# Kernel tuning notes

Hardware: AMD Instinct MI355X
Metric: run time of the kernel (lower is better)

Reference implementation:

```python
"""Hybrid diffusion / flow-matching backbone layer (parallel head groups, Hymba style).

Inputs:  x (BATCH, SEQ, D_MODEL) noisy latent tokens on a grid of width GRID_W,
         c (BATCH, D_MODEL) timestep + pooled condition vector,
         ctx (BATCH, CTX_LEN, D_MODEL) context tokens (un-noised prefix, no positions),
         c_ctx (D_MODEL,) learned modulation vector for context tokens, plus all weights.
Output:  (BATCH, SEQ, D_MODEL) latent stream after DEPTH layers and a final RMSNorm.

Per layer (same weights for context and latent tokens):
  macaron half-step SwiGLU FFN -> token mixing [GQA head group | bidirectional mLSTM head group]
  -> macaron half-step SwiGLU FFN, every sub-layer pre-RMSNorm + adaLN (shift, scale, gate).
"""
import jax, jax.numpy as jnp
from jax import lax


D_MODEL = 2048
BATCH = 8
SEQ = 2048
DEPTH = 1

GRID_W = 64
CTX_LEN = 256
HEAD_DIM = 128
MIX_WIDTH = D_MODEL
ATT_HEADS = MIX_WIDTH // 2 // HEAD_DIM
KV_HEADS = ATT_HEADS // 4
GROUP = ATT_HEADS // KV_HEADS
M_HEADS = (MIX_WIDTH - ATT_HEADS * HEAD_DIM) // HEAD_DIM
ATT_Q_W = ATT_HEADS * HEAD_DIM
KV_W = KV_HEADS * HEAD_DIM
M_W = M_HEADS * HEAD_DIM
N_GATES = 4 * M_HEADS
PROJ_WIDTH = ATT_Q_W + 2 * KV_W + 4 * M_W + N_GATES
SPLIT_POINTS = (ATT_Q_W, ATT_Q_W + KV_W, ATT_Q_W + 2 * KV_W, ATT_Q_W + 2 * KV_W + 2 * M_W,
                ATT_Q_W + 2 * KV_W + 3 * M_W, ATT_Q_W + 2 * KV_W + 4 * M_W)
AXIS_DIM = HEAD_DIM // 2
ROPE_THETA = 10000.0
Q_BLOCK = 128
MLSTM_CHUNK = 64
CONV_K = 5
D_FF = 256 * ((8 * D_MODEL // 3 + 255) // 256)
N_MOD = 9
RMS_EPS = 1e-6


def rms_norm(x, g):
    xf = x.astype(jnp.float32)
    y = xf * lax.rsqrt(jnp.mean(xf * xf, axis=-1, keepdims=True) + RMS_EPS)
    return (y * g.astype(jnp.float32)).astype(x.dtype)


def adaln(x, g, mod, i):
    return rms_norm(x, g) * (1 + mod[:, i + 1, None, :]) + mod[:, i, None, :]


def half_step_ffn(x, mod, i, g, w_up, w_down):
    h = adaln(x, g, mod, i)
    a, b = jnp.split(h @ w_up, 2, axis=-1)
    return x + 0.5 * mod[:, i + 2, None, :] * ((jax.nn.silu(a) * b) @ w_down)


def axial_rope_tables(rows):
    row = jnp.repeat(jnp.arange(rows), GRID_W).astype(jnp.float32)
    col = jnp.tile(jnp.arange(GRID_W), rows).astype(jnp.float32)
    inv = jnp.power(ROPE_THETA, -jnp.arange(0, AXIS_DIM, 2, dtype=jnp.float32) / AXIS_DIM)
    ang_r = row[:, None] * inv[None, :]
    ang_c = col[:, None] * inv[None, :]
    return (jnp.cos(ang_r), jnp.sin(ang_r), jnp.cos(ang_c), jnp.sin(ang_c))


def rotate_half(x, cos, sin):
    x1, x2 = jnp.split(x, 2, axis=-1)
    c, s = cos[:, None, :], sin[:, None, :]
    return jnp.concatenate([x1 * c - x2 * s, x2 * c + x1 * s], axis=-1)


def apply_axial_rope(x, rope):
    cr, sr, cc, sc = rope
    xr, xcol = jnp.split(x.astype(jnp.float32), 2, axis=-1)
    return jnp.concatenate([rotate_half(xr, cr, sr), rotate_half(xcol, cc, sc)], axis=-1).astype(x.dtype)


def short_conv(x, w, b):
    y = lax.conv_general_dilated(x, w[:, None, :].astype(x.dtype), window_strides=(1,),
                                 padding=[(CONV_K // 2, CONV_K // 2)],
                                 dimension_numbers=('NWC', 'WIO', 'NWC'),
                                 feature_group_count=x.shape[-1])
    return y + b


def mixer_projections(h, w_in, q_gain, k_gain, conv_w, conv_b, gate_b, rope):
    B, T, _ = h.shape
    aq, ak, av, mqk, mv, mo, gt = jnp.split(h @ w_in, SPLIT_POINTS, axis=-1)
    aq = rms_norm(aq.reshape(B, T, ATT_HEADS, HEAD_DIM), q_gain)
    ak = rms_norm(ak.reshape(B, T, KV_HEADS, HEAD_DIM), k_gain)
    if rope is not None:
        aq = apply_axial_rope(aq, rope)
        ak = apply_axial_rope(ak, rope)
    av = av.reshape(B, T, KV_HEADS, HEAD_DIM)
    mq, mk = jnp.split(jax.nn.silu(short_conv(mqk, conv_w, conv_b)), 2, axis=-1)
    mq = mq.reshape(B, T, M_HEADS, HEAD_DIM)
    mk = mk.reshape(B, T, M_HEADS, HEAD_DIM) * HEAD_DIM ** -0.5
    mv = mv.reshape(B, T, M_HEADS, HEAD_DIM)
    mo = jax.nn.sigmoid(mo)
    gt = (gt.astype(jnp.float32) + gate_b.astype(jnp.float32)).reshape(B, T, 4, M_HEADS)
    ig_f = gt[:, :, 0]
    lf_f = jax.nn.log_sigmoid(gt[:, :, 1])
    ig_b = gt[:, :, 2]
    lf_b = jax.nn.log_sigmoid(gt[:, :, 3])
    return (aq, ak, av), (mq, mk, mv, mo, ig_f, lf_f, ig_b, lf_b)


def attend(q, k, v):
    s = jnp.einsum('bqhgd,bkhd->bhgqk', q, k, preferred_element_type=jnp.float32) * HEAD_DIM ** -0.5
    p = jax.nn.softmax(s, axis=-1).astype(v.dtype)
    return jnp.einsum('bhgqk,bkhd->bqhgd', p, v)


def latent_attention(q, k_all, v_all):
    B, T = q.shape[:2]
    qb = q.reshape(B, T // Q_BLOCK, Q_BLOCK, KV_HEADS, GROUP, HEAD_DIM).swapaxes(0, 1)
    out = lax.map(lambda blk: attend(blk, k_all, v_all), qb)
    return out.swapaxes(0, 1).reshape(B, T, ATT_Q_W)


def mlstm_chunk(carry, inp):
    C0, n0, m0 = carry
    q, k, v, ig, lf = inp
    L = q.shape[2]
    b = jnp.cumsum(lf, axis=-1)
    lower = jnp.tril(jnp.ones((L, L), dtype=bool))
    d_log = jnp.where(lower, b[..., :, None] - b[..., None, :] + ig[..., None, :], -jnp.inf)
    inter = b + m0[..., None]
    m = jnp.maximum(inter, jnp.max(d_log, axis=-1))
    s = jnp.einsum('bhld,bhsd->bhls', q, k) * jnp.exp(d_log - m[..., None])
    a = jnp.exp(inter - m)
    num = jnp.einsum('bhls,bhsd->bhld', s, v) + a[..., None] * jnp.einsum('bhld,bhde->bhle', q, C0)
    den = jnp.abs(jnp.sum(s, axis=-1) + a * jnp.einsum('bhld,bhd->bhl', q, n0))
    h = num / jnp.maximum(den, jnp.exp(-m))[..., None]
    g = b[..., -1:] - b + ig
    total = b[..., -1] + m0
    m_new = jnp.maximum(total, jnp.max(g, axis=-1))
    wg = jnp.exp(g - m_new[..., None])
    decay = jnp.exp(total - m_new)
    C_new = decay[..., None, None] * C0 + jnp.einsum('bhs,bhsd,bhse->bhde', wg, k, v)
    n_new = decay[..., None] * n0 + jnp.einsum('bhs,bhsd->bhd', wg, k)
    return (C_new, n_new, m_new), h


def mlstm_scan(q, k, v, ig, lf, state):
    B, T, H, d = q.shape
    nc = T // MLSTM_CHUNK

    def chunks(a):
        a = a.astype(jnp.float32).reshape((B, nc, MLSTM_CHUNK) + a.shape[2:])
        return jnp.moveaxis(jnp.moveaxis(a, 3, 2), 1, 0)

    state, h = lax.scan(mlstm_chunk, state, (chunks(q), chunks(k), chunks(v), chunks(ig), chunks(lf)))
    h = jnp.moveaxis(jnp.moveaxis(h, 0, 1), 2, 3).reshape(B, T, H, d)
    return h, state


def mlstm_bidir(q, k, v, ig_f, lf_f, ig_b, lf_b, s_f, s_b):
    h_f, s_f = mlstm_scan(q, k, v, ig_f, lf_f, s_f)
    flip = lambda a: jnp.flip(a, axis=1)
    h_b, s_b = mlstm_scan(flip(q), flip(k), flip(v), flip(ig_b), flip(lf_b), s_b)
    return (h_f + flip(h_b)).astype(q.dtype), s_f, s_b


def mixer_output(att, hm, mo, m_gain, w_out):
    B, T = att.shape[:2]
    hm = rms_norm(hm, m_gain.reshape(M_HEADS, HEAD_DIM)) * mo.reshape(B, T, M_HEADS, HEAD_DIM)
    return jnp.concatenate([att.reshape(B, T, ATT_Q_W), hm.reshape(B, T, M_W)], axis=-1) @ w_out


def setup_inputs(seed: int = 0) -> dict:
    key = jax.random.key(seed)
    ks = jax.random.split(key, 20)
    D = D_MODEL
    nrm = lambda k, shape, scale: jax.random.normal(k, shape, jnp.float32) * scale
    f_bias = jnp.linspace(3.0, 6.0, M_HEADS, dtype=jnp.float32)
    gate_sel = jnp.array([0.0, 1.0, 0.0, 1.0], jnp.float32)
    gate_b = (nrm(ks[16], (DEPTH, 4, M_HEADS), 0.1)
              + gate_sel[None, :, None] * f_bias[None, None, :]).reshape(DEPTH, N_GATES)
    return {
        'x': nrm(ks[0], (BATCH, SEQ, D), 1.0),
        'c': nrm(ks[1], (BATCH, D), 1.0),
        'ctx': nrm(ks[2], (BATCH, CTX_LEN, D), 1.0),
        'c_ctx': nrm(ks[3], (D,), 1.0),
        'w_mod': nrm(ks[4], (DEPTH, D, N_MOD * D), 0.5 * D ** -0.5),
        'b_mod': nrm(ks[5], (DEPTH, N_MOD * D), 0.02),
        'g_norm': 1.0 + nrm(ks[6], (DEPTH, 3, D), 0.02),
        'w_ffn1_up': nrm(ks[7], (DEPTH, D, 2 * D_FF), D ** -0.5),
        'w_ffn1_down': nrm(ks[8], (DEPTH, D_FF, D), D_FF ** -0.5),
        'w_ffn2_up': nrm(ks[9], (DEPTH, D, 2 * D_FF), D ** -0.5),
        'w_ffn2_down': nrm(ks[10], (DEPTH, D_FF, D), D_FF ** -0.5),
        'w_in': nrm(ks[11], (DEPTH, D, PROJ_WIDTH), D ** -0.5),
        'q_gain': 1.0 + nrm(ks[12], (DEPTH, HEAD_DIM), 0.02),
        'k_gain': 1.0 + nrm(ks[13], (DEPTH, HEAD_DIM), 0.02),
        'conv_w': nrm(ks[14], (DEPTH, CONV_K, 2 * M_W), CONV_K ** -0.5),
        'conv_b': nrm(ks[15], (DEPTH, 2 * M_W), 0.02),
        'gate_b': gate_b,
        'm_gain': 1.0 + nrm(ks[17], (DEPTH, M_W), 0.02),
        'w_out': nrm(ks[18], (DEPTH, MIX_WIDTH, D), MIX_WIDTH ** -0.5),
        'g_final': 1.0 + nrm(ks[19], (D,), 0.02),
    }


def reference(x, c, ctx, c_ctx, w_mod, b_mod, g_norm, w_ffn1_up, w_ffn1_down, w_ffn2_up, w_ffn2_down,
              w_in, q_gain, k_gain, conv_w, conv_b, gate_b, m_gain, w_out, g_final):
    B, T, _ = x.shape
    ROWS = T // GRID_W
    rope = axial_rope_tables(ROWS)
    silu_c = jax.nn.silu(c)
    silu_cc = jax.nn.silu(c_ctx)[None, :]
    zero_state = (jnp.zeros((B, M_HEADS, HEAD_DIM, HEAD_DIM), jnp.float32),
                  jnp.zeros((B, M_HEADS, HEAD_DIM), jnp.float32),
                  jnp.zeros((B, M_HEADS), jnp.float32))
    xl, xc = x, ctx
    for l in range(DEPTH):
        mod_l = (silu_c @ w_mod[l] + b_mod[l]).reshape(B, N_MOD, D_MODEL)
        mod_c = (silu_cc @ w_mod[l] + b_mod[l]).reshape(1, N_MOD, D_MODEL)
        xl = half_step_ffn(xl, mod_l, 0, g_norm[l, 0], w_ffn1_up[l], w_ffn1_down[l])
        xc = half_step_ffn(xc, mod_c, 0, g_norm[l, 0], w_ffn1_up[l], w_ffn1_down[l])
        hl = adaln(xl, g_norm[l, 1], mod_l, 3)
        hc = adaln(xc, g_norm[l, 1], mod_c, 3)
        mix = (w_in[l], q_gain[l], k_gain[l], conv_w[l], conv_b[l], gate_b[l])
        (aq_l, ak_l, av_l), m_l = mixer_projections(hl, *mix, rope)
        (aq_c, ak_c, av_c), m_c = mixer_projections(hc, *mix, None)
        hm_c, st_f, st_b = mlstm_bidir(*m_c[:3], *m_c[4:], zero_state, zero_state)
        hm_l, _, _ = mlstm_bidir(*m_l[:3], *m_l[4:], st_f, st_b)
        att_l = latent_attention(aq_l, jnp.concatenate([ak_c, ak_l], axis=1),
                                 jnp.concatenate([av_c, av_l], axis=1))
        xl = xl + mod_l[:, 5, None, :] * mixer_output(att_l, hm_l, m_l[3], m_gain[l], w_out[l])
        xl = half_step_ffn(xl, mod_l, 6, g_norm[l, 2], w_ffn2_up[l], w_ffn2_down[l])
        if l + 1 < DEPTH:
            Bc, Tc = aq_c.shape[:2]
            att_c = attend(aq_c.reshape(Bc, Tc, KV_HEADS, GROUP, HEAD_DIM), ak_c, av_c)
            xc = xc + mod_c[:, 5, None, :] * mixer_output(att_c, hm_c, m_c[3], m_gain[l], w_out[l])
            xc = half_step_ffn(xc, mod_c, 6, g_norm[l, 2], w_ffn2_up[l], w_ffn2_down[l])
    return rms_norm(xl, g_final)
```

## Files before the change

### kernel.hip

```cpp
#include <hip/hip_runtime.h>
#include <hip/hip_cooperative_groups.h>
#include <cstdio>
#include <cstdint>
namespace cg = cooperative_groups;

#define LAS __attribute__((address_space(3)))
typedef unsigned short bf16_t;
typedef short bf16x8 __attribute__((ext_vector_type(8)));
typedef short s16x4 __attribute__((ext_vector_type(4)));
typedef float f32x4 __attribute__((ext_vector_type(4)));
typedef float f32x16 __attribute__((ext_vector_type(16)));
typedef unsigned u32x4 __attribute__((ext_vector_type(4)));
typedef unsigned u32x2 __attribute__((ext_vector_type(2)));

#ifndef PHMASK
#define PHMASK 0x1fff
#endif
#define HAS(k) ((PHMASK >> (k)) & 1)
#ifndef DUPMASK
#define DUPMASK 0
#endif
#ifndef MK_MULTI
#define MK_MULTI 0
#endif

constexpr int DM = 2048, NB = 8, TL = 2048, TCX = 256, NLAT = NB * TL, NCTX = NB * TCX, MR = NLAT + NCTX;
constexpr int DFF = 5632, NUP = 2 * DFF, PW = 5664, PWP = 5888, NMOD = 9, MODW = NMOD * DM;
constexpr int SKV = TCX + TL;
constexpr float RMS_EPS = 1e-6f;
constexpr int NPH = 13;

constexpr size_t al256(size_t x) { return (x + 255) / 256 * 256; }
constexpr size_t WS_MOD = 0;
constexpr size_t WS_CTR = WS_MOD + (size_t)9 * MODW * 4;
constexpr size_t WS_BAR = WS_CTR + 256;
constexpr size_t WS_ROPE = al256(WS_BAR + 3456 * 4);
constexpr size_t WS_WUP1 = al256(WS_ROPE + 4096 * 4);
constexpr size_t WS_WDN1 = WS_WUP1 + (size_t)NUP * DM * 2;
constexpr size_t WS_WIN = WS_WDN1 + (size_t)DM * DFF * 2;
constexpr size_t WS_WOUT = WS_WIN + (size_t)PWP * DM * 2;
constexpr size_t WS_WUP2 = WS_WOUT + (size_t)DM * DM * 2;
constexpr size_t WS_WDN2 = WS_WUP2 + (size_t)NUP * DM * 2;
constexpr size_t WS_H = WS_WDN2 + (size_t)DM * DFF * 2;
constexpr size_t WS_HID = WS_H + (size_t)MR * DM * 2;
constexpr size_t WS_Q = WS_HID;
constexpr size_t WS_K = WS_Q + (size_t)NLAT * 1024 * 2;
constexpr size_t WS_V = WS_K + (size_t)NB * SKV * 256 * 2;
constexpr size_t WS_MQK = WS_V + (size_t)NB * SKV * 256 * 2;
constexpr size_t WS_MV = WS_MQK + (size_t)MR * 2048 * 2;
constexpr size_t WS_MO = WS_MV + (size_t)MR * 1024 * 2;
constexpr size_t WS_PROJ_END = WS_MO + (size_t)NLAT * 1024 * 2;
constexpr size_t WS_ATT = WS_HID + (size_t)MR * DFF * 2;
constexpr size_t WS_PART = WS_ATT;
constexpr size_t WS_XC = WS_ATT + (size_t)NLAT * 2048 * 2;
constexpr size_t WS_GT = WS_XC;
constexpr size_t WS_END = WS_XC + (size_t)NCTX * DM * 4;
static_assert(WS_PROJ_END <= WS_ATT, "projection outputs must fit in the hidden buffer");

constexpr int LDS_STAGE = 131072;
constexpr int LDS_RED = LDS_STAGE;
constexpr int LDS_CTL = LDS_STAGE + 8192;
constexpr int LDS_BYTES = LDS_CTL + 64;
constexpr int QS_LD = 136, JS_LD = 72;
constexpr int ML_QS = 0, ML_KS = ML_QS + 64 * QS_LD * 2, ML_KT = ML_KS + 64 * QS_LD * 2, ML_VT = ML_KT + 128 * 64 * 2, ML_PS = ML_VT + 144 * 64 * 2,
              ML_C0 = ML_PS + 64 * JS_LD * 2, ML_SC = ML_C0 + 144 * QS_LD * 2, ML_CW = ML_SC + 5 * 64 * 4, ML_CB = ML_CW + 5 * 256 * 4, ML_END = ML_CB + 256 * 4;
static_assert(ML_END <= LDS_BYTES, "mLSTM LDS");

struct Params {
    const float *x, *c, *ctx, *c_ctx, *w_mod, *b_mod, *g_norm, *w_up1, *w_dn1, *w_up2, *w_dn2, *w_in, *q_gain, *k_gain, *conv_w, *conv_b, *gate_b, *m_gain, *w_out, *g_final;
    float* out; unsigned char* ws; int ph_lo, ph_hi;
};

__device__ __forceinline__ int otid() { int t = threadIdx.x; asm volatile("" : "+v"(t)); return t; }
__device__ __forceinline__ unsigned cvt_pk_bf16(float lo, float hi) { unsigned r; asm volatile("v_cvt_pk_bf16_f32 %0, %1, %2" : "=v"(r) : "v"(lo), "v"(hi)); return r; }
__device__ __forceinline__ float bf2f(unsigned short v) { return __uint_as_float(((unsigned)v) << 16); }
__device__ __forceinline__ float silu_f(float x) { return x * __builtin_amdgcn_rcpf(1.0f + __expf(-x)); }
__device__ __forceinline__ float sigmoid_f(float x) { return __builtin_amdgcn_rcpf(1.0f + __expf(-x)); }
__device__ __forceinline__ float logsigmoid_f(float x) { return fminf(x, 0.f) - __logf(1.0f + __expf(-fabsf(x))); }

namespace pg8 {
constexpr int BM = 256, BK = 64, HALF = 128, HTB = HALF * BK * 2, NXCD = 8, WGM = 8;
__device__ __forceinline__ int lds_byte(int r, int c) { const int st = (r >> 4) * 2 + (c >> 5), rr = r & 15, cc = c & 31, ob = rr * 64 + cc * 2; return st * 1024 + (ob ^ (((ob >> 9) & 1) << 5)); }
__device__ __forceinline__ void stage_rc(int b, int& R, int& C) { const int st = b / 1024, sb = b % 1024, swz = sb ^ (((sb >> 9) & 1) << 5); R = (st >> 1) * 16 + swz / 64; C = (st & 1) * 32 + (swz % 64) / 2; }
__device__ __forceinline__ int perm32(int rho) { const int n = rho >> 4, i = rho & 15; return 8 * (i >> 2) + 4 * n + (i & 3); }
struct Unit { int pm, pn, ks; };
struct Gemm { const bf16_t* A; const bf16_t* Bt; int M, N, K, ld; };
struct StaticOrder {
    int nM, nN, nwg, G, c, pm0, nNr;
    int n1, x_pm0, x_nm, x_pn0;
    __device__ void init(int M, int N, int G_, int c_, int pm0_ = 0, int ksplit = 1) { nM = M / BM; nNr = N / BM; nN = nNr * ksplit; nwg = nM * nN; G = G_; c = c_; pm0 = pm0_; n1 = nwg; x_pm0 = 0; x_nm = 1; x_pn0 = 0; }
    __device__ void extra(int pm0_, int nm, int pn0, int npn) { x_pm0 = pm0_; x_nm = nm; x_pn0 = pn0; nwg = n1 + nm * npn; }
    __device__ bool next(int i, Unit& u) const {
        const long L = (long)i * G + c; if (L >= nwg) return false;
        int wgid = (int)L; { const int q = nwg / NXCD, r = nwg % NXCD, xcd = wgid % NXCD, off = wgid / NXCD; wgid = (xcd < r ? xcd * (q + 1) : r * (q + 1) + (xcd - r) * q) + off; }
        if (wgid >= n1) { const int e = wgid - n1; u.pm = x_pm0 + e % x_nm; u.pn = x_pn0 + e / x_nm; u.ks = 0; return true; }
        const int nig = WGM * nN, gid = wgid / nig, fm = gid * WGM, gsz = (nM - fm) < WGM ? (nM - fm) : WGM;
        u.pm = pm0 + fm + ((wgid % nig) % gsz); const int pe = (wgid % nig) / gsz; u.pn = pe % nNr; u.ks = pe / nNr; return true;
    }
};

template <class Epi>
__device__ __forceinline__ void gemm_phase(LAS unsigned char* lds, const Gemm g, const StaticOrder& S, const Epi& E) {
    const int tid = otid(), wid = __builtin_amdgcn_readfirstlane(tid >> 6), lane = tid & 63, wr = wid >> 2, wc = wid & 3, fr = lane & 15, fq = lane >> 4;
    const int K = g.K, nt = K / BK;
    unsigned voffA[2], voffB[2];
#pragma unroll
    for (int i = 0; i < 2; ++i) { int R, C; stage_rc(tid * 16 + i * 8192, R, C); const int Rb = Epi::PERM ? ((R & ~31) + perm32(R & 31)) : R;
        voffA[i] = (unsigned)(R * g.ld + C) * 2u; voffB[i] = (unsigned)(Rb * g.ld + C) * 2u; }
    const size_t kstep = (size_t)(BK * 2);
    const size_t hstep = (size_t)HALF * g.ld * 2;
    const size_t ksB = (size_t)K * 2;
    const size_t tstep = 2 * hstep;
    const unsigned ldsw = (unsigned)wid * 1024u;
    const int aoff = lds_byte(wr * 64 + fr, fq * 8), boff = lds_byte(wc * 32 + fr, fq * 8);
#define PG8_SA(b, h) (((b) * 2 + (h)) * HTB)
#define PG8_SB(b, h) ((4 + (b) * 2 + (h)) * HTB)
#define PG8_STAGE(bufoff, gbase, voff) do { _Pragma("unroll") for (int _i = 0; _i < 2; ++_i) \
        __builtin_amdgcn_global_load_lds((const unsigned*)((const char*)(gbase) + (voff)[_i]), (LAS unsigned*)(lds + (bufoff) + ldsw + _i * 8192), 16, 0, 0); } while (0)
#define PG8_LDA(dst, b, h) do { _Pragma("unroll") for (int m = 0; m < 4; ++m) _Pragma("unroll") for (int k = 0; k < 2; ++k) dst[m][k] = *(const LAS bf16x8*)(lds + PG8_SA(b, h) + aoff + m * 2048 + k * 1024); } while (0)
#define PG8_LDB(dst, b, h) do { _Pragma("unroll") for (int n = 0; n < 2; ++n) _Pragma("unroll") for (int k = 0; k < 2; ++k) dst[n][k] = *(const LAS bf16x8*)(lds + PG8_SB(b, h) + boff + n * 2048 + k * 1024); } while (0)
#define PG8_MMA(ai, bj, At, Bt) do { __builtin_amdgcn_s_setprio(1); _Pragma("unroll") for (int m = 0; m < 4; ++m) _Pragma("unroll") for (int n = 0; n < 2; ++n) _Pragma("unroll") for (int k = 0; k < 2; ++k) \
        acc[ai][bj][m][n] = __builtin_amdgcn_mfma_f32_16x16x32_bf16(Bt[n][k], At[m][k], acc[ai][bj][m][n], 0, 0, 0); __builtin_amdgcn_s_setprio(0); } while (0)
#define PG8_WAIT_V(n) asm volatile("s_waitcnt vmcnt(" #n ")" ::: "memory")
#define PG8_WAIT_L(n) asm volatile("s_waitcnt lgkmcnt(" #n ")" ::: "memory")
#define PG8_BAR __builtin_amdgcn_s_barrier()
#define PG8_SCHED __builtin_amdgcn_sched_barrier(0)
    Unit cur, nxt; int ui = 0;
    if (!S.next(0, cur)) return;
// ... 168 lines not shown
                    f32x4 cs = (f32x4){1.f, 1.f, 1.f, 1.f}, sn = (f32x4){0.f, 0.f, 0.f, 0.f};
                    if (!isctx) { const int pos = (wc >> 1) ? (tok & 63) : (tok >> 6); const int ro = pos * 32 + (wc & 1) * 16 + 4 * fq; cs = *(const f32x4*)(rope + ro); sn = *(const f32x4*)(rope + 2048 + ro); }
#pragma unroll
                    for (int bj = 0; bj < 2; ++bj) {
                        const f32x4 pr = *(const LAS f32x4*)(red + (rl * 2 + bj) * 4);
                        const float rs = __builtin_amdgcn_rsqf((pr[0] + pr[1] + pr[2] + pr[3]) * (1.0f / 128.0f) + RMS_EPS);
                        const f32x4 x1 = acc[ai][bj][m][0] * rs * g1, x2 = acc[ai][bj][m][1] * rs * g2;
                        const f32x4 y1 = x1 * cs - x2 * sn, y2 = x2 * cs + x1 * sn;
                        if (pn < 4) { if (!isctx) { bf16_t* qp = Q + (size_t)gr * 1024 + (pn * 2 + bj) * 128 + d1; st4(qp, y1); st4(qp + 32, y2); } }
                        else { bf16_t* kp = K + ((size_t)bidx * SKV + (isctx ? tok : TCX + tok)) * 256 + bj * 128 + d1; st4(kp, y1); st4(kp + 32, y2); }
                    }
                    __builtin_amdgcn_sched_barrier(0);
                }
        } else {
            const int cc0 = wc * 32 + 4 * fq;
#pragma unroll
            for (int ai = 0; ai < 2; ++ai)
#pragma unroll
                for (int m = 0; m < 4; ++m) {
                    const int gr = grow0 + ai * 128 + m * 16;
                    int bidx, tok; if (isctx) { bidx = (gr - NLAT) >> 8; tok = (gr - NLAT) & 255; } else { bidx = gr >> 11; tok = gr & 2047; }
#pragma unroll
                    for (int bj = 0; bj < 2; ++bj)
#pragma unroll
                        for (int n = 0; n < 2; ++n) {
                            const int cc = cc0 + bj * 128 + n * 16; const f32x4 v = acc[ai][bj][m][n];
                            if (pn == 5) st4(V + ((size_t)bidx * SKV + (isctx ? tok : TCX + tok)) * 256 + cc, v);
                            else if (pn < 14) st4(MQK + (size_t)gr * 2048 + (pn - 6) * 256 + cc, v);
                            else if (pn < 18) st4(MV + (size_t)gr * 1024 + (pn - 14) * 256 + cc, v);
                            else if (pn < 22) { if (!isctx) { f32x4 s; s[0] = sigmoid_f(v[0]); s[1] = sigmoid_f(v[1]); s[2] = sigmoid_f(v[2]); s[3] = sigmoid_f(v[3]); st4(MO + (size_t)gr * 1024 + (pn - 18) * 256 + cc, s); } }
                            else if (cc < 32) {
                                f32x4 t = v + *(const f32x4*)(gb + cc);
                                if (fq >= 2) { t[0] = logsigmoid_f(t[0]); t[1] = logsigmoid_f(t[1]); t[2] = logsigmoid_f(t[2]); t[3] = logsigmoid_f(t[3]); }
                                *(f32x4*)(GT + (size_t)MR * 32 + (size_t)gr * 32 + cc) = t;
                            }
                        }
                    __builtin_amdgcn_sched_barrier(0);
                }
        }
    }
};

__device__ __forceinline__ int up_src(int slot) { const int pn = slot >> 8, r = slot & 255; return (r >> 7) * DFF + pn * 128 + (r & 127); }
template <int MAP  >
__device__ __forceinline__ void prep_tile(const float* __restrict__ W, int Nsrc, bf16_t* __restrict__ Bt, int Kdim, int nt, int kt, LAS float* tl) {
    const int tid = otid();
    { const int n4 = tid & 63, kk = tid >> 6; const int slot = nt * 256 + 4 * n4;
      const int src = MAP == 0 ? slot : (MAP == 1 ? up_src(slot) : win_src(slot));
      f32x4 v[8];
#pragma unroll
      for (int pss = 0; pss < 8; ++pss) { v[pss] = (f32x4){0.f, 0.f, 0.f, 0.f}; if (src >= 0) v[pss] = *(const f32x4*)(W + (size_t)(kt * 64 + kk + pss * 8) * Nsrc + src); }
#pragma unroll
      for (int pss = 0; pss < 8; ++pss) *(LAS f32x4*)(tl + (kk + pss * 8) * 260 + 4 * n4) = v[pss]; }
    __syncthreads();
    { const int n = tid >> 1, kh = (tid & 1) * 32;
#pragma unroll
      for (int q = 0; q < 4; ++q) { float v[8];
#pragma unroll
          for (int e = 0; e < 8; ++e) v[e] = tl[(kh + q * 8 + e) * 260 + n];
          u32x4 w; w.x = cvt_pk_bf16(v[0], v[1]); w.y = cvt_pk_bf16(v[2], v[3]); w.z = cvt_pk_bf16(v[4], v[5]); w.w = cvt_pk_bf16(v[6], v[7]);
          *(u32x4*)(Bt + (size_t)(nt * 256 + n) * Kdim + kt * 64 + kh + q * 8) = w; } }
    __syncthreads();
}
__device__ __forceinline__ void prep_weights(const Params& p, LAS unsigned char* lds, int grp, int idx, int n) {
    LAS float* tl = (LAS float*)lds;
    constexpr int T_UP = (NUP / 256) * (DM / 64), T_DN = (DM / 256) * (DFF / 64), T_IN = (PWP / 256) * (DM / 64), T_OUT = (DM / 256) * (DM / 64);
    const int tot = grp == 1 ? T_IN + T_OUT : T_UP + T_DN;
// ... 14 lines not shown
    float* mod = (float*)(p.ws + WS_MOD);
    LAS float* sv = (LAS float*)lds;
    LAS float* red = (LAS float*)(lds + 9 * 512 * 4);
    for (int item = bid; do_mod && item < 576; item += G) {
        const int cb = item >> 2, ks = item & 3;
        for (int i = tid; i < 9 * 512; i += 512) { const int b = i >> 9, k = i & 511; const float cv = b < 8 ? p.c[b * DM + ks * 512 + k] : p.c_ctx[ks * 512 + k]; sv[i] = silu_f(cv); }
        __syncthreads();
        const int c4 = tid & 31, kr = tid >> 5;
        f32x4 a[9];
#pragma unroll
        for (int b = 0; b < 9; ++b) a[b] = (f32x4){0.f, 0.f, 0.f, 0.f};
        for (int kk = kr; kk < 512; kk += 16) {
            const f32x4 w = *(const f32x4*)(p.w_mod + (size_t)(ks * 512 + kk) * MODW + cb * 128 + c4 * 4);
#pragma unroll
            for (int b = 0; b < 9; ++b) a[b] += w * sv[b * 512 + kk];
        }
#pragma unroll
        for (int b = 0; b < 9; ++b) *(LAS f32x4*)(red + (kr * 9 + b) * 128 + c4 * 4) = a[b];
        __syncthreads();
        for (int o = tid; o < 9 * 128; o += 512) { const int b = o >> 7, cidx = o & 127; float s = 0.f;
#pragma unroll
            for (int r = 0; r < 16; ++r) s += red[(r * 9 + b) * 128 + cidx];
            const int col = cb * 128 + cidx; if (ks == 0) s += p.b_mod[col];
            atomicAdd(mod + (size_t)b * MODW + col, s); }
        __syncthreads();
    }
    if (bid == G - 1) { float* rope = (float*)(p.ws + WS_ROPE);
        for (int i = tid; i < 2048; i += 512) { const int pos = i >> 5, idx = i & 31; const float inv = exp2f(-(float)idx * (13.287712379549449f / 32.0f)); const float ang = (float)pos * inv;
            rope[i] = cosf(ang); rope[2048 + i] = sinf(ang); } }
    prep_weights(p, lds, 0, bid, G);
}

template <int MODE>
__device__ __forceinline__ void phase_rows(const float* src_l, const float* src_c, int nrows, const float* g, const float* mod, int midx, bf16_t* outb, float* outf, const float* part) {
    const int wave = otid() >> 6, lane = otid() & 63;
    const int stride = gridDim.x * 8;
    for (int r0 = blockIdx.x * 8 + wave; r0 < nrows; r0 += 2 * stride) {
        f32x4 v[2][8]; float ss[2] = {0.f, 0.f};
#pragma unroll
        for (int q = 0; q < 2; ++q) {
            const int r = r0 + q * stride;
            if (r < nrows) {
                const bool isctx = r >= NLAT; const float* xp = isctx ? src_c + (size_t)(r - NLAT) * DM : src_l + (size_t)r * DM;
#pragma unroll
                for (int k = 0; k < 8; ++k) v[q][k] = *(const f32x4*)(xp + (k * 64 + lane) * 4);
                if (isctx && part) {
                    const float* gt = mod + (size_t)(8 * NMOD + 2) * DM; const float* pp = part + (size_t)(r - NLAT) * DM;
#pragma unroll
                    for (int k = 0; k < 8; ++k) { const int c = (k * 64 + lane) * 4;
                        const f32x4 sum = (*(const f32x4*)(pp + c) + *(const f32x4*)(pp + (size_t)NCTX * DM + c)) + (*(const f32x4*)(pp + (size_t)2 * NCTX * DM + c) + *(const f32x4*)(pp + (size_t)3 * NCTX * DM + c));
                        v[q][k] += *(const f32x4*)(gt + c) * 0.5f * sum; }
                }
#pragma unroll
                for (int k = 0; k < 8; ++k) ss[q] += v[q][k][0] * v[q][k][0] + v[q][k][1] * v[q][k][1] + v[q][k][2] * v[q][k][2] + v[q][k][3] * v[q][k][3];
            }
        }
#pragma unroll
        for (int o = 32; o >= 1; o >>= 1) { ss[0] += __shfl_xor(ss[0], o); ss[1] += __shfl_xor(ss[1], o); }
#pragma unroll
        for (int q = 0; q < 2; ++q) {
            const int r = r0 + q * stride;
            if (r < nrows) {
                const float rs = rsqrtf(ss[q] * (1.0f / DM) + RMS_EPS);
                if (MODE == 0) {
                    const int b = r >= NLAT ? 8 : (r >> 11);
                    const float* sh = mod + (size_t)(b * NMOD + midx) * DM; const float* sc = sh + DM;
#pragma unroll
                    for (int k = 0; k < 8; ++k) { const int c = (k * 64 + lane) * 4; const f32x4 gg = *(const f32x4*)(g + c), s1 = *(const f32x4*)(sc + c), s0 = *(const f32x4*)(sh + c);
                        const f32x4 y = v[q][k] * rs * gg * (s1 + 1.0f) + s0; u32x2 w; w.x = cvt_pk_bf16(y[0], y[1]); w.y = cvt_pk_bf16(y[2], y[3]); *(u32x2*)(outb + (size_t)r * DM + c) = w; }
                } else {
#pragma unroll
                    for (int k = 0; k < 8; ++k) { const int c = (k * 64 + lane) * 4; const f32x4 gg = *(const f32x4*)(g + c); *(f32x4*)(outf + (size_t)r * DM + c) = v[q][k] * rs * gg; }
                }
            }
        }
    }
}

__device__ __forceinline__ f32x4 mfma16g(bf16x8 a, bf16x8 b, f32x4 c) { return __builtin_amdgcn_mfma_f32_16x16x32_bf16(a, b, c, 0, 0, 0); }
__device__ __forceinline__ void phase_gates(const Params& p, unsigned char* ws, LAS unsigned char* lds) {
    const int tid = otid(), wave = tid >> 6, lane = tid & 63, fr = lane & 15, fq = lane >> 4;
    const bf16_t* H = (const bf16_t*)(ws + WS_H); const bf16_t* Wg = (const bf16_t*)(ws + WS_WIN) + (size_t)5632 * DM; float* GT = (float*)(ws + WS_GT);
    asm volatile("s_waitcnt vmcnt(0)" ::: "memory"); __syncthreads();
    const int stride = gridDim.x * 8, nit = (MR + stride - 1) / stride, nloc = nit * 8;
    f32x4 acc[5][2];
#pragma unroll
    for (int mt = 0; mt < 5; ++mt) { acc[mt][0] = (f32x4){0.f, 0.f, 0.f, 0.f}; acc[mt][1] = acc[mt][0]; }
    size_t aoffs[5]; bool ok[5];
#pragma unroll
    for (int mt = 0; mt < 5; ++mt) { const int lid = mt * 16 + fr; const int row = blockIdx.x * 8 + (lid & 7) + (lid >> 3) * stride; ok[mt] = lid < nloc && row < MR; aoffs[mt] = (size_t)(ok[mt] ? row : 0) * DM; }
    if (nloc <= 80) {
#pragma unroll 2
        for (int ks = 0; ks < 8; ++ks) {
            const int k = wave * 256 + ks * 32 + fq * 8;
            const bf16x8 b0 = *(const bf16x8*)(Wg + (size_t)fr * DM + k), b1 = *(const bf16x8*)(Wg + (size_t)(16 + fr) * DM + k);
#pragma unroll
            for (int mt = 0; mt < 5; ++mt) { bf16x8 a = *(const bf16x8*)(H + aoffs[mt] + k); if (!ok[mt]) a = (bf16x8){0, 0, 0, 0, 0, 0, 0, 0};
                acc[mt][0] = mfma16g(a, b0, acc[mt][0]); acc[mt][1] = mfma16g(a, b1, acc[mt][1]); }
        }
        LAS f32x4* part = (LAS f32x4*)lds;
#pragma unroll
        for (int mt = 0; mt < 5; ++mt) { part[((wave * 5 + mt) * 2 + 0) * 64 + lane] = acc[mt][0]; part[((wave * 5 + mt) * 2 + 1) * 64 + lane] = acc[mt][1]; }
        __syncthreads();
        LAS float* pf = (LAS float*)lds;
        for (int o = tid; o < 80 * 32; o += 512) {
            const int rl = o >> 5, col = o & 31, mt = rl >> 4, rr = rl & 15, ln = (rr >> 2) * 16 + (col & 15), j = rr & 3, nt = col >> 4;
            float sum = 0.f;
#pragma unroll
            for (int w = 0; w < 8; ++w) sum += pf[((((w * 5 + mt) * 2 + nt) * 64 + ln) << 2) + j];
            const int row = blockIdx.x * 8 + (rl & 7) + (rl >> 3) * stride;
            if (rl < nloc && row < MR) { float v = sum + p.gate_b[col]; if ((col >> 3) & 1) v = logsigmoid_f(v); GT[(size_t)row * 32 + col] = v; }
        }
        __syncthreads();
    }
}

namespace att {
constexpr int D = 128, NW = 8, QBLK = 32, KVBLK = 64;
constexpr float SCALE = 0.088388347648318440f, THR = 8.f;
constexpr int LDQ = 1024, LDK = 256, LDO = 2048;
constexpr size_t SHM_V = KVBLK * D * 2, SHM_K = KVBLK * D * 2, SHM_ATTN = 2 * SHM_V + 2 * SHM_K + NW * 64 * 4;
#define KSWZ(row, colB) ((row) * 256 + ((colB) ^ (((row) & 7) << 4)))
#define SBAR() __builtin_amdgcn_sched_barrier(0)
__device__ __forceinline__ int crow(int r, int hi) { return (r & 3) + 8 * (r >> 2) + 4 * hi; }
__device__ __forceinline__ void partialSM(f32x16& p0, f32x16& p1, float& m_reg, float& mn, float& alpha) {
  constexpr float C = SCALE * 1.4426950408889634f;
  float pmax = p0[0]; for (int r = 1; r < 16; ++r) pmax = fmaxf(pmax, p0[r]); for (int r = 0; r < 16; ++r) pmax = fmaxf(pmax, p1[r]);
  { auto rr = __builtin_amdgcn_permlane32_swap(__float_as_uint(pmax), __float_as_uint(pmax), false, false);
    pmax = fmaxf(__uint_as_float(rr[0]), __uint_as_float(rr[1])); }
  if (__builtin_expect(__all(pmax - m_reg <= THR / SCALE), 1)) { mn = m_reg; alpha = 1.f; }
  else { mn = fmaxf(m_reg, pmax); alpha = __builtin_amdgcn_exp2f((m_reg - mn) * C); m_reg = mn; }
  float mnC = -mn * C;
  for (int r = 0; r < 16; ++r) p0[r] = fmaf(p0[r], C, mnC); for (int r = 0; r < 16; ++r) p1[r] = fmaf(p1[r], C, mnC);
  for (int r = 0; r < 16; ++r) p0[r] = __builtin_amdgcn_exp2f(p0[r]);
}
__device__ __forceinline__ void finishSM(f32x16& p0, f32x16& p1, float alpha, float& l_reg, bf16x8& pa0, bf16x8& pa1, bf16x8& pa2, bf16x8& pa3) {
  for (int r = 0; r < 16; ++r) p1[r] = __builtin_amdgcn_exp2f(p1[r]);
  float ps = 0; for (int r = 0; r < 16; ++r) ps += p0[r]; for (int r = 0; r < 16; ++r) ps += p1[r];
  { auto rr = __builtin_amdgcn_permlane32_swap(__float_as_uint(ps), __float_as_uint(ps), false, false);
    ps = __uint_as_float(rr[0]) + __uint_as_float(rr[1]); }
  l_reg = l_reg * alpha + ps;
#define PK4(P, BASE, OUT) do { unsigned a0 = cvt_pk_bf16(P[BASE + 0], P[BASE + 1]), a1 = cvt_pk_bf16(P[BASE + 2], P[BASE + 3]);   \
    unsigned b0 = cvt_pk_bf16(P[BASE + 4], P[BASE + 5]), b1 = cvt_pk_bf16(P[BASE + 6], P[BASE + 7]);                              \
    auto r0 = __builtin_amdgcn_permlane32_swap(a0, b0, false, false); auto r1 = __builtin_amdgcn_permlane32_swap(a1, b1, false, false); \
    u32x4 w = {r0[0], r1[0], r0[1], r1[1]}; OUT = *reinterpret_cast<bf16x8*>(&w); } while (0)
  PK4(p0, 0, pa0); PK4(p0, 8, pa1); PK4(p1, 0, pa2); PK4(p1, 8, pa3);
// ... 282 lines not shown
        if ((++sp & 255u) == 0u) { if (xb_ld(&bar[XB_TMO])) break; if (sp > XB_SPIN_CAP) { atomicAdd(&bar[XB_TMO], 1u); break; } }
    }
    nloc = mine > 0u ? mine : 1u; nx = cnt > 0u ? cnt : 1u;
}
__device__ __forceinline__ void xcd_barrier(const XcdBarrier& b) {
    asm volatile("s_waitcnt vmcnt(0)" ::: "memory");
    __syncthreads();
    if (threadIdx.x == 0) {
        unsigned* bar = b.bar;
        __builtin_amdgcn_s_waitcnt(0);
        unsigned nloc = b.st[0], nx = b.st[1];
        if (nloc == 0u) { xcd_barrier_complete(bar, b.x, nloc, nx); b.st[0] = nloc; b.st[1] = nx; }
        const unsigned old = xb_add(&bar[XB_XSUB(b.x)], 1u);
        const unsigned gen = old / nloc;
        if (old + 1u == (gen + 1u) * nloc) {
            __builtin_amdgcn_fence(__ATOMIC_RELEASE, "agent");
            asm volatile("s_waitcnt vmcnt(0)" ::: "memory");
            const unsigned og = xb_add(&bar[XB_TOP], 1u);
            const unsigned tg = og / nx;
            if (og + 1u == (tg + 1u) * nx) xb_add(&bar[XB_TOPGEN], 1u);
            else XB_SPIN(xb_ld(&bar[XB_TOPGEN]) == tg, bar);
            __builtin_amdgcn_fence(__ATOMIC_ACQUIRE, "agent");
            xb_add(&bar[XB_XGEN(b.x)], 1u);
            asm volatile("s_waitcnt vmcnt(0)" ::: "memory");
        } else {
            XB_SPIN(xb_ld(&bar[XB_XGEN(b.x)]) == gen, bar);
            __builtin_amdgcn_fence(__ATOMIC_ACQUIRE, "agent");
            asm volatile("s_waitcnt vmcnt(0)" ::: "memory");
        }
    }
    __syncthreads();
}

__global__ void __launch_bounds__(512, 2) fwd_megakernel(Params p0) {
    extern __shared__ __attribute__((aligned(16))) unsigned char lds_raw[];
    LAS unsigned char* lds = (LAS unsigned char*)lds_raw;
    if (threadIdx.x < 16) ((LAS unsigned*)(lds + LDS_CTL))[threadIdx.x] = 0u;
    __syncthreads();
    XcdBarrier xbar; xbar.bar = (unsigned*)(p0.ws + WS_BAR); xbar.x = 0; xbar.st = (volatile LAS unsigned*)(lds + LDS_CTL + 16);
    if (p0.ph_hi - p0.ph_lo > 1) xbar = xcd_barrier_post((unsigned*)(p0.ws + WS_BAR), (volatile LAS unsigned*)(lds + LDS_CTL + 16));
    for (int ph = p0.ph_lo; ph < p0.ph_hi; ++ph) {
#if defined(__HIP_DEVICE_COMPILE__)
        const __attribute__((address_space(4))) Params* pp = (const __attribute__((address_space(4))) Params*)__builtin_amdgcn_kernarg_segment_ptr();
        asm volatile("" : "+s"(pp));
        const Params p = *pp;
        int G = gridDim.x, bid = blockIdx.x; asm volatile("" : "+s"(G), "+s"(bid));
#else
        const Params p = p0; int G = 0, bid = 0;
#endif
        unsigned char* ws = p.ws;
        float* mod = (float*)(ws + WS_MOD);
        for (int rep = 0; rep < (((DUPMASK >> ph) & 1) ? 2 : 1); ++rep)
        if (HAS(0) && ph == 0) {
            phase_prep(p, lds, rep == 0);
        } else if (HAS(1) && (ph == 1 || ph == 4 || ph == 9)) {
            const float* sl = ph == 1 ? p.x : p.out; const float* scx = p.ctx;
            const int nrows = ph == 9 ? NLAT : MR, midx = ph == 1 ? 0 : (ph == 4 ? 3 : 6);
            phase_rows<0>(sl, scx, nrows, p.g_norm + (ph == 1 ? 0 : (ph == 4 ? 1 : 2)) * DM, mod, midx, (bf16_t*)(ws + WS_H), nullptr, ph == 4 ? (const float*)(ws + WS_PART) : nullptr);
            if (ph == 4) phase_gates(p, ws, lds);
        } else if (HAS(2) && (ph == 2 || ph == 10)) {
            pg8::Gemm g{(const bf16_t*)(ws + WS_H), (const bf16_t*)(ws + (ph == 2 ? WS_WUP1 : WS_WUP2)), ph == 2 ? MR : NLAT, NUP, DM, DM};
            pg8::StaticOrder S; S.init(g.M, g.N, G, bid);
            EpiSwiglu E{(bf16_t*)(ws + WS_HID)};
            pg8::gemm_phase<EpiSwiglu>(lds, g, S, E);
            if (ph == 2) { const int busy = S.nwg % G; const int i0 = busy != 0 ? bid - busy : bid, nn = busy != 0 ? G - busy : G;
                if (i0 >= 0) { prep_weights(p, lds, 1, i0, nn); prep_weights(p, lds, 2, i0, nn); } }
        } else if (HAS(3) && (ph == 3 || ph == 8 || ph == 11)) {
            pg8::Gemm g;
            if (ph == 3) g = pg8::Gemm{(const bf16_t*)(ws + WS_HID), (const bf16_t*)(ws + WS_WDN1), NLAT, DM, DFF, DFF};
            else if (ph == 8) g = pg8::Gemm{(const bf16_t*)(ws + WS_ATT), (const bf16_t*)(ws + WS_WOUT), NLAT, DM, DM, DM};
            else g = pg8::Gemm{(const bf16_t*)(ws + WS_HID), (const bf16_t*)(ws + WS_WDN2), NLAT, DM, DFF, DFF};
            pg8::StaticOrder S; S.init(g.M, g.N, G, bid);
            EpiResid E{ph == 3 ? p.x : p.out, p.ctx, p.out, nullptr, mod, ph == 3 ? 2 : (ph == 8 ? 5 : 8), ph == 8 ? 1.0f : 0.5f};
            pg8::gemm_phase<EpiResid>(lds, g, S, E);
            if (ph == 3) {
                pg8::Gemm g2{(const bf16_t*)(ws + WS_HID), (const bf16_t*)(ws + WS_WDN1), NCTX, DM, DFF / 4, DFF};
                pg8::StaticOrder S2; S2.init(NCTX, DM, G, bid, 64, 4);
                EpiPartial E2{(float*)(ws + WS_PART)};
                pg8::gemm_phase<EpiPartial>(lds, g2, S2, E2);
            }
        } else if (HAS(5) && ph == 5) {
            pg8::Gemm g{(const bf16_t*)(ws + WS_H), (const bf16_t*)(ws + WS_WIN), NLAT, 5632, DM, DM};
            pg8::StaticOrder S; S.init(g.M, g.N, G, bid); S.extra(64, 8, 4, 14);
            EpiWin E{(bf16_t*)(ws + WS_Q), (bf16_t*)(ws + WS_K), (bf16_t*)(ws + WS_V), (bf16_t*)(ws + WS_MQK), (bf16_t*)(ws + WS_MV), (bf16_t*)(ws + WS_MO), (float*)(ws + WS_GT),
                     p.q_gain, p.k_gain, p.gate_b, (const float*)(ws + WS_ROPE), (LAS float*)(lds + LDS_RED)};
            pg8::gemm_phase<EpiWin>(lds, g, S, E);
        } else if (HAS(6) && ph == 6) {
#if !defined(NO_MLSTM)
            for (int s = bid; s < 128 && rep == 0; s += G) mlstm_stream(p, lds, s);
#endif
#if !defined(NO_ATTN)
            {
                int* ctr = (int*)(ws + WS_CTR) + rep * 8;
                for (int qi = 0; qi < 8; ++qi) {
                    const int bq = (bid + qi) & 7;
                    for (;;) {
                        __syncthreads();
                        if (otid() == 0) { int v = __hip_atomic_load(ctr + bq, __ATOMIC_RELAXED, __HIP_MEMORY_SCOPE_AGENT); if (v < 64) v = atomicAdd(ctr + bq, 1); *(LAS int*)(lds + LDS_CTL) = v; }
                        __syncthreads();
                        const int u = *(LAS int*)(lds + LDS_CTL);
                        if (u >= 64) break;
                        attn_unit(p, lds_raw, bq * 64 + u);
                    }
                }
            }
#endif
        } else if (HAS(7) && ph == 7) {
            phase_combine(p);
        } else if (HAS(12) && ph == 12) {
            phase_rows<1>(p.out, nullptr, NLAT, p.g_final, nullptr, 0, nullptr, p.out, nullptr);
        }
        if (ph + 1 < p0.ph_hi) {
            if (p0.ph_hi > 1000) cg::this_grid().sync(); else xcd_barrier(xbar);
        }
    }
}

extern "C" void kernel_launch(void* const* d_in, const int* in_sizes, int n_in, void* d_out, int out_size, void* d_ws, size_t ws_size, hipStream_t stream) {
    static int grid = 0;
    if (grid == 0) {
        if (n_in != 20 || out_size != NLAT * DM || ws_size < WS_END) { fprintf(stderr, "kernel_launch: unexpected shapes (n_in %d out %d ws %zu need %zu)\n", n_in, out_size, ws_size, (size_t)WS_END); grid = -1; return; }
        int dev = 0, cus = 0, per_cu = 0;
        hipGetDevice(&dev); hipDeviceGetAttribute(&cus, hipDeviceAttributeMultiprocessorCount, dev);
        if (hipFuncSetAttribute((const void*)fwd_megakernel, hipFuncAttributeMaxDynamicSharedMemorySize, LDS_BYTES) != hipSuccess) { fprintf(stderr, "kernel_launch: hipFuncSetAttribute failed\n"); grid = -1; return; }
        hipOccupancyMaxActiveBlocksPerMultiprocessor(&per_cu, (const void*)fwd_megakernel, 512, LDS_BYTES);
        if (per_cu < 1) { fprintf(stderr, "kernel_launch: occupancy query says %d blocks per CU\n", per_cu); per_cu = 1; }
        (void)hipGetLastError();
        grid = cus * 1;
    }
    if (grid < 0) return;
    (void)hipMemsetAsync((char*)d_ws + WS_MOD, 0, (size_t)(WS_ROPE - WS_MOD), stream);
    Params p{};
    p.x = (const float*)d_in[0]; p.c = (const float*)d_in[1]; p.ctx = (const float*)d_in[2]; p.c_ctx = (const float*)d_in[3]; p.w_mod = (const float*)d_in[4]; p.b_mod = (const float*)d_in[5];
    p.g_norm = (const float*)d_in[6]; p.w_up1 = (const float*)d_in[7]; p.w_dn1 = (const float*)d_in[8]; p.w_up2 = (const float*)d_in[9]; p.w_dn2 = (const float*)d_in[10]; p.w_in = (const float*)d_in[11];
    p.q_gain = (const float*)d_in[12]; p.k_gain = (const float*)d_in[13]; p.conv_w = (const float*)d_in[14]; p.conv_b = (const float*)d_in[15]; p.gate_b = (const float*)d_in[16]; p.m_gain = (const float*)d_in[17];
    p.w_out = (const float*)d_in[18]; p.g_final = (const float*)d_in[19]; p.out = (float*)d_out; p.ws = (unsigned char*)d_ws;
#if MK_MULTI
    for (int ph = 0; ph < NPH; ++ph) { p.ph_lo = ph; p.ph_hi = ph + 1; hipLaunchKernelGGL(fwd_megakernel, dim3(grid), dim3(512), LDS_BYTES, stream, p); }
#else
    p.ph_lo = 0; p.ph_hi = NPH;
    void* args[] = {&p};
    hipError_t e = hipLaunchCooperativeKernel((const void*)fwd_megakernel, dim3(grid), dim3(512), args, LDS_BYTES, stream);
    if (e != hipSuccess) fprintf(stderr, "cooperative launch failed: %s (grid %d)\n", hipGetErrorString(e), grid);
#endif
}
// ... 1 lines not shown
```

Before: 3.430 ms.

## Fuse row-norm phases into residual GEMM tails via per-panel handoff counters

```diff
diff --git a/kernel.hip b/kernel.hip
--- a/kernel.hip
+++ b/kernel.hip
@@ -34,7 +34,8 @@
 constexpr size_t WS_MOD = 0;
 constexpr size_t WS_CTR = WS_MOD + (size_t)9 * MODW * 4;
 constexpr size_t WS_BAR = WS_CTR + 256;
-constexpr size_t WS_ROPE = al256(WS_BAR + 3456 * 4);
+constexpr size_t WS_PCNT = al256(WS_BAR + 3456 * 4);
+constexpr size_t WS_ROPE = WS_PCNT + (size_t)3 * 64 * 256;
 constexpr size_t WS_WUP1 = al256(WS_ROPE + 4096 * 4);
 constexpr size_t WS_WDN1 = WS_WUP1 + (size_t)NUP * DM * 2;
 constexpr size_t WS_WIN = WS_WDN1 + (size_t)DM * DFF * 2;
@@ -49,11 +50,11 @@
 constexpr size_t WS_MQK = WS_V + (size_t)NB * SKV * 256 * 2;
 constexpr size_t WS_MV = WS_MQK + (size_t)MR * 2048 * 2;
 constexpr size_t WS_MO = WS_MV + (size_t)MR * 1024 * 2;
-constexpr size_t WS_PROJ_END = WS_MO + (size_t)NLAT * 1024 * 2;
+constexpr size_t WS_GT = WS_MO + (size_t)NLAT * 1024 * 2;
+constexpr size_t WS_PROJ_END = WS_GT + (size_t)MR * 32 * 4;
 constexpr size_t WS_ATT = WS_HID + (size_t)MR * DFF * 2;
 constexpr size_t WS_PART = WS_ATT;
 constexpr size_t WS_XC = WS_ATT + (size_t)NLAT * 2048 * 2;
-constexpr size_t WS_GT = WS_XC;
 constexpr size_t WS_END = WS_XC + (size_t)NCTX * DM * 4;
 static_assert(WS_PROJ_END <= WS_ATT, "projection outputs must fit in the hidden buffer");
 
@@ -87,13 +88,10 @@
 struct Gemm { const bf16_t* A; const bf16_t* Bt; int M, N, K, ld; };
 struct StaticOrder {
     int nM, nN, nwg, G, c, pm0, nNr;
-    int n1, x_pm0, x_nm, x_pn0;
-    __device__ void init(int M, int N, int G_, int c_, int pm0_ = 0, int ksplit = 1) { nM = M / BM; nNr = N / BM; nN = nNr * ksplit; nwg = nM * nN; G = G_; c = c_; pm0 = pm0_; n1 = nwg; x_pm0 = 0; x_nm = 1; x_pn0 = 0; }
-    __device__ void extra(int pm0_, int nm, int pn0, int npn) { x_pm0 = pm0_; x_nm = nm; x_pn0 = pn0; nwg = n1 + nm * npn; }
+    __device__ void init(int M, int N, int G_, int c_, int pm0_ = 0, int ksplit = 1) { nM = M / BM; nNr = N / BM; nN = nNr * ksplit; nwg = nM * nN; G = G_; c = c_; pm0 = pm0_; }
     __device__ bool next(int i, Unit& u) const {
         const long L = (long)i * G + c; if (L >= nwg) return false;
         int wgid = (int)L; { const int q = nwg / NXCD, r = nwg % NXCD, xcd = wgid % NXCD, off = wgid / NXCD; wgid = (xcd < r ? xcd * (q + 1) : r * (q + 1) + (xcd - r) * q) + off; }
-        if (wgid >= n1) { const int e = wgid - n1; u.pm = x_pm0 + e % x_nm; u.pn = x_pn0 + e / x_nm; u.ks = 0; return true; }
         const int nig = WGM * nN, gid = wgid / nig, fm = gid * WGM, gsz = (nM - fm) < WGM ? (nM - fm) : WGM;
         u.pm = pm0 + fm + ((wgid % nig) % gsz); const int pe = (wgid % nig) / gsz; u.pn = pe % nNr; u.ks = pe / nNr; return true;
     }
@@ -328,7 +326,7 @@
                             else if (cc < 32) {
                                 f32x4 t = v + *(const f32x4*)(gb + cc);
                                 if (fq >= 2) { t[0] = logsigmoid_f(t[0]); t[1] = logsigmoid_f(t[1]); t[2] = logsigmoid_f(t[2]); t[3] = logsigmoid_f(t[3]); }
-                                *(f32x4*)(GT + (size_t)MR * 32 + (size_t)gr * 32 + cc) = t;
+                                *(f32x4*)(GT + (size_t)gr * 32 + cc) = t;
                             }
                         }
                     __builtin_amdgcn_sched_barrier(0);
@@ -409,10 +407,11 @@
 }
 
 template <int MODE>
-__device__ __forceinline__ void phase_rows(const float* src_l, const float* src_c, int nrows, const float* g, const float* mod, int midx, bf16_t* outb, float* outf, const float* part) {
+__device__ __forceinline__ void phase_rows(const float* src_l, const float* src_c, int nrows, const float* g, const float* mod, int midx, bf16_t* outb, float* outf, const float* part,
+                                           int rbase = -1, int rstride = 0) {
     const int wave = otid() >> 6, lane = otid() & 63;
-    const int stride = gridDim.x * 8;
-    for (int r0 = blockIdx.x * 8 + wave; r0 < nrows; r0 += 2 * stride) {
+    const int stride = rbase < 0 ? gridDim.x * 8 : rstride;
+    for (int r0 = (rbase < 0 ? blockIdx.x * 8 : rbase) + wave; r0 < nrows; r0 += 2 * stride) {
         f32x4 v[2][8]; float ss[2] = {0.f, 0.f};
 #pragma unroll
         for (int q = 0; q < 2; ++q) {
@@ -451,44 +450,6 @@
                 }
             }
         }
-    }
-}
-
-__device__ __forceinline__ f32x4 mfma16g(bf16x8 a, bf16x8 b, f32x4 c) { return __builtin_amdgcn_mfma_f32_16x16x32_bf16(a, b, c, 0, 0, 0); }
-__device__ __forceinline__ void phase_gates(const Params& p, unsigned char* ws, LAS unsigned char* lds) {
-    const int tid = otid(), wave = tid >> 6, lane = tid & 63, fr = lane & 15, fq = lane >> 4;
-    const bf16_t* H = (const bf16_t*)(ws + WS_H); const bf16_t* Wg = (const bf16_t*)(ws + WS_WIN) + (size_t)5632 * DM; float* GT = (float*)(ws + WS_GT);
-    asm volatile("s_waitcnt vmcnt(0)" ::: "memory"); __syncthreads();
-    const int stride = gridDim.x * 8, nit = (MR + stride - 1) / stride, nloc = nit * 8;
-    f32x4 acc[5][2];
-#pragma unroll
-    for (int mt = 0; mt < 5; ++mt) { acc[mt][0] = (f32x4){0.f, 0.f, 0.f, 0.f}; acc[mt][1] = acc[mt][0]; }
-    size_t aoffs[5]; bool ok[5];
-#pragma unroll
-    for (int mt = 0; mt < 5; ++mt) { const int lid = mt * 16 + fr; const int row = blockIdx.x * 8 + (lid & 7) + (lid >> 3) * stride; ok[mt] = lid < nloc && row < MR; aoffs[mt] = (size_t)(ok[mt] ? row : 0) * DM; }
-    if (nloc <= 80) {
-#pragma unroll 2
-        for (int ks = 0; ks < 8; ++ks) {
-            const int k = wave * 256 + ks * 32 + fq * 8;
-            const bf16x8 b0 = *(const bf16x8*)(Wg + (size_t)fr * DM + k), b1 = *(const bf16x8*)(Wg + (size_t)(16 + fr) * DM + k);
-#pragma unroll
-            for (int mt = 0; mt < 5; ++mt) { bf16x8 a = *(const bf16x8*)(H + aoffs[mt] + k); if (!ok[mt]) a = (bf16x8){0, 0, 0, 0, 0, 0, 0, 0};
-                acc[mt][0] = mfma16g(a, b0, acc[mt][0]); acc[mt][1] = mfma16g(a, b1, acc[mt][1]); }
-        }
-        LAS f32x4* part = (LAS f32x4*)lds;
-#pragma unroll
-        for (int mt = 0; mt < 5; ++mt) { part[((wave * 5 + mt) * 2 + 0) * 64 + lane] = acc[mt][0]; part[((wave * 5 + mt) * 2 + 1) * 64 + lane] = acc[mt][1]; }
-        __syncthreads();
-        LAS float* pf = (LAS float*)lds;
-        for (int o = tid; o < 80 * 32; o += 512) {
-            const int rl = o >> 5, col = o & 31, mt = rl >> 4, rr = rl & 15, ln = (rr >> 2) * 16 + (col & 15), j = rr & 3, nt = col >> 4;
-            float sum = 0.f;
-#pragma unroll
-            for (int w = 0; w < 8; ++w) sum += pf[((((w * 5 + mt) * 2 + nt) * 64 + ln) << 2) + j];
-            const int row = blockIdx.x * 8 + (rl & 7) + (rl >> 3) * stride;
-            if (rl < nloc && row < MR) { float v = sum + p.gate_b[col]; if ((col >> 3) & 1) v = logsigmoid_f(v); GT[(size_t)row * 32 + col] = v; }
-        }
-        __syncthreads();
     }
 }
 
@@ -837,6 +798,17 @@
     __syncthreads();
 }
 
+__device__ __forceinline__ void panel_handoff(unsigned* cnt, unsigned need) {
+    asm volatile("s_waitcnt vmcnt(0)" ::: "memory"); __syncthreads();
+    if (threadIdx.x == 0) {
+        __builtin_amdgcn_fence(__ATOMIC_RELEASE, "agent"); asm volatile("s_waitcnt vmcnt(0)" ::: "memory");
+        (void)__hip_atomic_fetch_add(cnt, 1u, __ATOMIC_RELAXED, __HIP_MEMORY_SCOPE_AGENT);
+        unsigned sp = 0u; while (__hip_atomic_load(cnt, __ATOMIC_RELAXED, __HIP_MEMORY_SCOPE_AGENT) < need) { __builtin_amdgcn_s_sleep(1); if (++sp > (1u << 22)) break; }
+        __builtin_amdgcn_fence(__ATOMIC_ACQUIRE, "agent"); asm volatile("s_waitcnt vmcnt(0)" ::: "memory");
+    }
+    __syncthreads();
+}
+
 __global__ void __launch_bounds__(512, 2) fwd_megakernel(Params p0) {
     extern __shared__ __attribute__((aligned(16))) unsigned char lds_raw[];
     LAS unsigned char* lds = (LAS unsigned char*)lds_raw;
@@ -855,21 +827,24 @@
 #endif
         unsigned char* ws = p.ws;
         float* mod = (float*)(ws + WS_MOD);
+        const bool fuse = (G == 256) && (p0.ph_hi - p0.ph_lo > 1);
+        if (fuse && (ph == 9 || ph == 12)) continue;
         for (int rep = 0; rep < (((DUPMASK >> ph) & 1) ? 2 : 1); ++rep)
         if (HAS(0) && ph == 0) {
             phase_prep(p, lds, rep == 0);
         } else if (HAS(1) && (ph == 1 || ph == 4 || ph == 9)) {
             const float* sl = ph == 1 ? p.x : p.out; const float* scx = p.ctx;
             const int nrows = ph == 9 ? NLAT : MR, midx = ph == 1 ? 0 : (ph == 4 ? 3 : 6);
+            if (fuse && ph == 4)
+                phase_rows<0>(sl, scx, MR, p.g_norm + DM, mod, 3, (bf16_t*)(ws + WS_H), nullptr, (const float*)(ws + WS_PART), NLAT + bid * 8, G * 8);
+            else
             phase_rows<0>(sl, scx, nrows, p.g_norm + (ph == 1 ? 0 : (ph == 4 ? 1 : 2)) * DM, mod, midx, (bf16_t*)(ws + WS_H), nullptr, ph == 4 ? (const float*)(ws + WS_PART) : nullptr);
-            if (ph == 4) phase_gates(p, ws, lds);
         } else if (HAS(2) && (ph == 2 || ph == 10)) {
             pg8::Gemm g{(const bf16_t*)(ws + WS_H), (const bf16_t*)(ws + (ph == 2 ? WS_WUP1 : WS_WUP2)), ph == 2 ? MR : NLAT, NUP, DM, DM};
             pg8::StaticOrder S; S.init(g.M, g.N, G, bid);
             EpiSwiglu E{(bf16_t*)(ws + WS_HID)};
             pg8::gemm_phase<EpiSwiglu>(lds, g, S, E);
-            if (ph == 2) { const int busy = S.nwg % G; const int i0 = busy != 0 ? bid - busy : bid, nn = busy != 0 ? G - busy : G;
-                if (i0 >= 0) { prep_weights(p, lds, 1, i0, nn); prep_weights(p, lds, 2, i0, nn); } }
+            if (ph == 2) { const int busy = S.nwg % G; if (busy != 0 && bid >= busy) prep_weights(p, lds, 1, bid - busy, G - busy); else if (busy == 0) prep_weights(p, lds, 1, bid, G); }
         } else if (HAS(3) && (ph == 3 || ph == 8 || ph == 11)) {
             pg8::Gemm g;
             if (ph == 3) g = pg8::Gemm{(const bf16_t*)(ws + WS_HID), (const bf16_t*)(ws + WS_WDN1), NLAT, DM, DFF, DFF};
@@ -878,6 +853,14 @@
             pg8::StaticOrder S; S.init(g.M, g.N, G, bid);
             EpiResid E{ph == 3 ? p.x : p.out, p.ctx, p.out, nullptr, mod, ph == 3 ? 2 : (ph == 8 ? 5 : 8), ph == 8 ? 1.0f : 0.5f};
             pg8::gemm_phase<EpiResid>(lds, g, S, E);
+            if (fuse) {
+                pg8::Unit u0; S.next(0, u0);
+                unsigned* cnt = (unsigned*)(ws + WS_PCNT) + ((ph == 3 ? 0 : (ph == 8 ? 1 : 2)) * 64 + u0.pm) * 64;
+                panel_handoff(cnt, 4u);
+                const int r0 = u0.pm * 256 + (u0.pn & 3) * 64;
+                if (ph == 11) phase_rows<1>(p.out, nullptr, r0 + 64, p.g_final, nullptr, 0, nullptr, p.out, nullptr, r0, 8);
+                else phase_rows<0>(p.out, nullptr, r0 + 64, p.g_norm + (ph == 3 ? 1 : 2) * DM, mod, ph == 3 ? 3 : 6, (bf16_t*)(ws + WS_H), nullptr, nullptr, r0, 8);
+            }
             if (ph == 3) {
                 pg8::Gemm g2{(const bf16_t*)(ws + WS_HID), (const bf16_t*)(ws + WS_WDN1), NCTX, DM, DFF / 4, DFF};
                 pg8::StaticOrder S2; S2.init(NCTX, DM, G, bid, 64, 4);
@@ -885,11 +868,12 @@
                 pg8::gemm_phase<EpiPartial>(lds, g2, S2, E2);
             }
         } else if (HAS(5) && ph == 5) {
-            pg8::Gemm g{(const bf16_t*)(ws + WS_H), (const bf16_t*)(ws + WS_WIN), NLAT, 5632, DM, DM};
-            pg8::StaticOrder S; S.init(g.M, g.N, G, bid); S.extra(64, 8, 4, 14);
+            pg8::Gemm g{(const bf16_t*)(ws + WS_H), (const bf16_t*)(ws + WS_WIN), MR, PWP, DM, DM};
+            pg8::StaticOrder S; S.init(g.M, g.N, G, bid);
             EpiWin E{(bf16_t*)(ws + WS_Q), (bf16_t*)(ws + WS_K), (bf16_t*)(ws + WS_V), (bf16_t*)(ws + WS_MQK), (bf16_t*)(ws + WS_MV), (bf16_t*)(ws + WS_MO), (float*)(ws + WS_GT),
                      p.q_gain, p.k_gain, p.gate_b, (const float*)(ws + WS_ROPE), (LAS float*)(lds + LDS_RED)};
             pg8::gemm_phase<EpiWin>(lds, g, S, E);
+            { const int busy = S.nwg % G; if (busy != 0 && bid >= busy) prep_weights(p, lds, 2, bid - busy, G - busy); else if (busy == 0) prep_weights(p, lds, 2, bid, G); }
         } else if (HAS(6) && ph == 6) {
 #if !defined(NO_MLSTM)
             for (int s = bid; s < 128 && rep == 0; s += G) mlstm_stream(p, lds, s);
@@ -915,7 +899,7 @@
         } else if (HAS(12) && ph == 12) {
             phase_rows<1>(p.out, nullptr, NLAT, p.g_final, nullptr, 0, nullptr, p.out, nullptr);
         }
-        if (ph + 1 < p0.ph_hi) {
+        if (ph + 1 < p0.ph_hi && !(fuse && ph == 11)) {
             if (p0.ph_hi > 1000) cg::this_grid().sync(); else xcd_barrier(xbar);
         }
     }
```

New measurement: 3.399 ms. About the same (-0.9%).
